# Kernel tuning notes

Measured on AMD Instinct MI355X. Metric: run time of the kernel, lower is better.

The kernel has to match this reference:

```python
import jax, jax.numpy as jnp
from jax import lax
import numpy as np


D_MODEL = 1024
BATCH = 4
SEQ = 4096
DEPTH = 4

D_MIX = D_MODEL
D_CONV = D_MIX // 4
D_CONF = D_MIX // 4
D_DN = D_MIX // 2
DN_HEADS = 4
DN_HEAD_DIM = D_DN // DN_HEADS
SHORT_CONV_W = 3
CONF_CONV_W = 31
DN_CONV_W = 4
DN_CHUNK = 64
D_FF = ((8 * D_MODEL + 3 * 256 - 1) // (3 * 256)) * 256
IN_COLS = 3 * D_CONV + 2 * D_CONF + 4 * D_DN + 2 * DN_HEADS
N_MOD = 6
EPS = 1e-6


def rmsnorm(x, g):
    xf = x.astype(jnp.float32)
    y = xf * lax.rsqrt(jnp.mean(xf * xf, axis=-1, keepdims=True) + EPS)
    return y.astype(x.dtype) * g


def layernorm(x, g, b):
    xf = x.astype(jnp.float32)
    mu = jnp.mean(xf, axis=-1, keepdims=True)
    var = jnp.mean(jnp.square(xf - mu), axis=-1, keepdims=True)
    return ((xf - mu) * lax.rsqrt(var + 1e-5)).astype(x.dtype) * g + b


def causal_dwconv(x, w):
    K, C = w.shape
    xp = jnp.pad(x, ((0, 0), (K - 1, 0), (0, 0)))
    return lax.conv_general_dilated(xp, w[:, None, :].astype(x.dtype), window_strides=(1,), padding='VALID',
                                    dimension_numbers=('NWC', 'WIO', 'NWC'), feature_group_count=C)


def l2norm(x):
    return x * lax.rsqrt(jnp.sum(x * x, axis=-1, keepdims=True) + EPS)


def chunk_gated_delta_rule(q, k, v, g, beta):
    Bsz, T, H, Dk = q.shape
    C = DN_CHUNK
    N = T // C
    def to_chunks(t):
        return t.reshape(Bsz, N, C, H, -1).transpose(0, 3, 1, 2, 4)
    q = to_chunks(q) * (Dk ** -0.5)
    k = to_chunks(k)
    v = to_chunks(v)
    beta = beta.reshape(Bsz, N, C, H).transpose(0, 3, 1, 2)
    g = jnp.cumsum(g.reshape(Bsz, N, C, H).transpose(0, 3, 1, 2), axis=-1)
    causal = jnp.tril(jnp.ones((C, C), dtype=bool))
    strict = jnp.tril(jnp.ones((C, C), dtype=bool), -1)
    diff = g[..., :, None] - g[..., None, :]
    decay = jnp.where(causal, jnp.exp(jnp.where(causal, diff, 0.0)), 0.0)
    k_beta = k * beta[..., None]
    v_beta = v * beta[..., None]
    Lm = jnp.where(strict, jnp.einsum('bhncd,bhnsd->bhncs', k_beta, k) * decay, 0.0)
    eye = jnp.eye(C, dtype=q.dtype)
    Tm = lax.linalg.triangular_solve(eye + Lm, jnp.broadcast_to(eye, Lm.shape), left_side=True,
                                     lower=True, unit_diagonal=True)
    u = jnp.einsum('bhncs,bhnse->bhnce', Tm, v_beta)
    w = jnp.einsum('bhncs,bhnsd->bhncd', Tm, k_beta * jnp.exp(g)[..., None])
    qk = jnp.where(causal, jnp.einsum('bhncd,bhnsd->bhncs', q, k) * decay, 0.0)

    def step(S, inp):
        q_i, k_i, u_i, w_i, g_i, qk_i = inp
        v_new = u_i - jnp.einsum('bhcd,bhde->bhce', w_i, S)
        o = (jnp.einsum('bhcd,bhde->bhce', q_i * jnp.exp(g_i)[..., None], S)
             + jnp.einsum('bhcs,bhse->bhce', qk_i, v_new))
        g_last = g_i[..., -1]
        S = (S * jnp.exp(g_last)[..., None, None]
             + jnp.einsum('bhcd,bhce->bhde', k_i * jnp.exp(g_last[..., None] - g_i)[..., None], v_new))
        return S, o

    xs = tuple(jnp.moveaxis(t, 2, 0) for t in (q, k, u, w, g, qk))
    S0 = jnp.zeros((Bsz, H, Dk, v.shape[-1]), jnp.float32)
    _, o = lax.scan(step, S0, xs)
    return o.transpose(1, 0, 3, 2, 4).reshape(Bsz, T, H, -1)


def setup_inputs(seed: int = 0) -> dict:
    key = jax.random.key(seed)
    ks = jax.random.split(key, 24)
    f32 = jnp.float32
    def nrm(k, shape, scale):
        return jax.random.normal(k, shape, f32) * scale
    L, D = DEPTH, D_MODEL
    dt = jax.random.uniform(ks[13], (L, DN_HEADS), f32, minval=1e-3, maxval=0.1)
    return {
        'x': nrm(ks[0], (BATCH, SEQ, D), 1.0),
        'c': nrm(ks[1], (BATCH, D), 1.0),
        'w_ada': nrm(ks[2], (L, D, N_MOD * D), 0.5 * D ** -0.5),
        'b_ada': nrm(ks[3], (L, N_MOD * D), 0.02),
        'norm_mix_g': 1.0 + nrm(ks[4], (L, D), 0.02),
        'norm_ffn_g': 1.0 + nrm(ks[5], (L, D), 0.02),
        'w_in': nrm(ks[6], (L, D, IN_COLS), D ** -0.5),
        'conv_a_w': nrm(ks[7], (L, SHORT_CONV_W, D_CONV), SHORT_CONV_W ** -0.5),
        'conf_dw_w': nrm(ks[8], (L, CONF_CONV_W, D_CONF), CONF_CONV_W ** -0.5),
        'conf_dw_b': nrm(ks[9], (L, D_CONF), 0.02),
        'conf_ln_g': 1.0 + nrm(ks[10], (L, D_CONF), 0.02),
        'conf_ln_b': nrm(ks[11], (L, D_CONF), 0.02),
        'dn_conv_w': nrm(ks[12], (L, DN_CONV_W, 3 * D_DN), DN_CONV_W ** -0.5),
        'dn_a_log': jnp.log(jax.random.uniform(ks[14], (L, DN_HEADS), f32, minval=1.0, maxval=16.0)),
        'dn_dt_bias': dt + jnp.log(-jnp.expm1(-dt)),
        'dn_norm_g': 1.0 + nrm(ks[15], (L, DN_HEAD_DIM), 0.02),
        'w_out': nrm(ks[16], (L, D_MIX, D), D_MIX ** -0.5),
        'w_ffn_in': nrm(ks[17], (L, D, 2 * D_FF), D ** -0.5),
        'w_ffn_out': nrm(ks[18], (L, D_FF, D), D_FF ** -0.5),
        'final_norm_g': 1.0 + nrm(ks[19], (D,), 0.02),
    }


def reference(x, c, w_ada, b_ada, norm_mix_g, norm_ffn_g, w_in, conv_a_w, conf_dw_w, conf_dw_b,
              conf_ln_g, conf_ln_b, dn_conv_w, dn_a_log, dn_dt_bias, dn_norm_g, w_out,
              w_ffn_in, w_ffn_out, final_norm_g):
    Bsz, T, _ = x.shape
    c_act = jax.nn.silu(c)
    sizes = [D_CONV] * 3 + [D_CONF] * 2 + [D_DN] * 4 + [DN_HEADS] * 2
    split_idx = np.cumsum(sizes)[:-1].tolist()
    for l in range(DEPTH):
        mod = (c_act @ w_ada[l] + b_ada[l])[:, None, :]
        sh1, sc1, g1, sh2, sc2, g2 = jnp.split(mod, N_MOD, axis=-1)

        h = rmsnorm(x, norm_mix_g[l]) * (1.0 + sc1) + sh1
        proj = h @ w_in[l]
        (a_b, a_c, a_v, b_a, b_g, c_q, c_k, c_v, c_z, c_alpha, c_beta) = jnp.split(proj, split_idx, axis=-1)

        y_a = a_b * causal_dwconv(a_c * a_v, conv_a_w[l])

        u = b_a * jax.nn.sigmoid(b_g)
        u = causal_dwconv(u, conf_dw_w[l]) + conf_dw_b[l]
        y_b = jax.nn.silu(layernorm(u, conf_ln_g[l], conf_ln_b[l]))

        qkv = jax.nn.silu(causal_dwconv(jnp.concatenate([c_q, c_k, c_v], axis=-1), dn_conv_w[l]))
        q, k, v = jnp.split(qkv.astype(jnp.float32), 3, axis=-1)
        q = l2norm(q.reshape(Bsz, T, DN_HEADS, DN_HEAD_DIM))
        k = l2norm(k.reshape(Bsz, T, DN_HEADS, DN_HEAD_DIM))
        v = v.reshape(Bsz, T, DN_HEADS, DN_HEAD_DIM)
        gdec = -jnp.exp(dn_a_log[l].astype(jnp.float32)) * jax.nn.softplus(
            c_alpha.astype(jnp.float32) + dn_dt_bias[l].astype(jnp.float32))
        beta = jax.nn.sigmoid(c_beta.astype(jnp.float32))
        o = chunk_gated_delta_rule(q, k, v, gdec, beta).astype(x.dtype)
        z = c_z.reshape(Bsz, T, DN_HEADS, DN_HEAD_DIM)
        y_c = (rmsnorm(o, dn_norm_g[l]) * jax.nn.silu(z)).reshape(Bsz, T, D_DN)

        mix = jnp.concatenate([y_a, y_b, y_c], axis=-1) @ w_out[l]
        x = x + g1 * mix

        h = rmsnorm(x, norm_ffn_g[l]) * (1.0 + sc2) + sh2
        gate, up = jnp.split(h @ w_ffn_in[l], 2, axis=-1)
        x = x + g2 * ((jax.nn.silu(gate) * up) @ w_ffn_out[l])
    return rmsnorm(x, final_norm_g)
```

## Files before the change

### kernel.hip

```cpp
#include <hip/hip_runtime.h>
#include <hip/hip_cooperative_groups.h>
#include <cstdio>
namespace cg = cooperative_groups;

#ifndef ONE_LAUNCH
#define ONE_LAUNCH 1
#endif
#ifndef REPEAT_MASK
#define REPEAT_MASK 0
#endif

#define LAS __attribute__((address_space(3)))
typedef unsigned short bf16_t;
typedef short bf16x8 __attribute__((ext_vector_type(8)));
typedef float f32x4 __attribute__((ext_vector_type(4)));
typedef float f32x2 __attribute__((ext_vector_type(2)));
typedef unsigned u32x4 __attribute__((ext_vector_type(4)));
typedef unsigned u32x2 __attribute__((ext_vector_type(2)));
typedef __bf16 nbf16x2 __attribute__((ext_vector_type(2)));

constexpr int MTOK = 16384, DM = 1024, NL = 4, NB = 4, SEQ = 4096;
constexpr int NIN = 3336, NINP = 3584, DFF = 2816, NF1 = 2 * DFF, NMOD = 6 * DM;
constexpr int LDS_BYTES = 131072 + 64 + 6144 + 17408, LDS_BAR_OFF = 131072, LDS_CW_OFF = 131072 + 64, LDS_TF_OFF = LDS_CW_OFF + 6144;
constexpr int NPH = 1 + 9 * NL + 1;

constexpr size_t SZ_WIN = (size_t)NL * NINP * DM * 2, SZ_WOUT = (size_t)NL * DM * DM * 2, SZ_WF1 = (size_t)NL * NF1 * DM * 2, SZ_WF2 = (size_t)NL * DM * DFF * 2;
constexpr size_t WS_WIN = 0, WS_WOUT = WS_WIN + SZ_WIN, WS_WF1 = WS_WOUT + SZ_WOUT, WS_WF2 = WS_WF1 + SZ_WF1;
constexpr size_t WS_MOD = WS_WF2 + SZ_WF2;
constexpr size_t WS_ALAST = WS_MOD + (size_t)NL * NB * NMOD * 4;
constexpr size_t WS_H = WS_ALAST + 4096;
constexpr size_t WS_YCAT = WS_H + (size_t)MTOK * DM * 2;
constexpr size_t WS_PROJ = WS_YCAT + (size_t)MTOK * DM * 2;
constexpr int ITEM_BYTES = 90112, OFF_W = 0, OFF_Q = 16384, OFF_KT = 32768, OFF_QK = 49152, OFF_U = 57344;
constexpr size_t WS_DELTA = WS_PROJ + (size_t)MTOK * NINP * 2;
constexpr size_t WS_BAR = WS_DELTA + (size_t)1024 * ITEM_BYTES;
constexpr size_t WS_END = WS_BAR + 16384;

struct P {
    const float *x, *c, *w_ada, *b_ada, *norm_mix_g, *norm_ffn_g, *w_in, *conv_a_w, *conf_dw_w, *conf_dw_b, *conf_ln_g, *conf_ln_b,
        *dn_conv_w, *dn_a_log, *dn_dt_bias, *dn_norm_g, *w_out, *w_ffn_in, *w_ffn_out, *final_norm_g;
    float* out; unsigned char* ws; int ph_lo, ph_hi;
};

__device__ __forceinline__ float bf2f(bf16_t v) { return __uint_as_float(((unsigned)v) << 16); }
__device__ __forceinline__ unsigned pk2(float a, float b) { f32x2 v = {a, b}; nbf16x2 r = __builtin_convertvector(v, nbf16x2); return __builtin_bit_cast(unsigned, r); }
__device__ __forceinline__ bf16_t f2bf(float a) { return (bf16_t)(pk2(a, 0.f) & 0xffffu); }
__device__ __forceinline__ float lo16(unsigned w) { return __uint_as_float(w << 16); }
__device__ __forceinline__ float hi16(unsigned w) { return __uint_as_float(w & 0xffff0000u); }
__device__ __forceinline__ float sigmoid_f(float v) { return __builtin_amdgcn_rcpf(1.f + __expf(-v)); }
__device__ __forceinline__ float silu_f(float v) { return v * sigmoid_f(v); }
__device__ __forceinline__ float wave_sum(float v) {
#pragma unroll
    for (int o = 32; o; o >>= 1) v += __shfl_xor(v, o);
    return v;
}
__device__ __forceinline__ void unpack8(const u32x4 w, float (&f)[8]) {
    f[0] = lo16(w.x); f[1] = hi16(w.x); f[2] = lo16(w.y); f[3] = hi16(w.y); f[4] = lo16(w.z); f[5] = hi16(w.z); f[6] = lo16(w.w); f[7] = hi16(w.w);
}
__device__ __forceinline__ u32x4 pack8(const float (&f)[8]) { u32x4 w; w.x = pk2(f[0], f[1]); w.y = pk2(f[2], f[3]); w.z = pk2(f[4], f[5]); w.w = pk2(f[6], f[7]); return w; }
#define MFMA16(a, b, c) __builtin_amdgcn_mfma_f32_16x16x32_bf16((a), (b), (c), 0, 0, 0)

namespace pg8 {
constexpr int BM = 256, BK = 64, HALF = 128, HTB = HALF * BK * 2, STAGE_BYTES = 8 * HTB, NXCD = 8, WGM = 8;
__host__ __device__ __forceinline__ int lds_byte(int r, int c) { const int st = (r >> 4) * 2 + (c >> 5), rr = r & 15, cc = c & 31, ob = rr * 64 + cc * 2; return st * 1024 + (ob ^ (((ob >> 9) & 1) << 5)); }
__host__ __device__ __forceinline__ void stage_rc(int b, int& R, int& C) { const int st = b / 1024, sb = b % 1024, swz = sb ^ (((sb >> 9) & 1) << 5); R = (st >> 1) * 16 + swz / 64; C = (st & 1) * 32 + (swz % 64) / 2; }
__host__ __device__ __forceinline__ int perm32(int rho) { const int n = rho >> 4, i = rho & 15; return 8 * (i >> 2) + 4 * n + (i & 3); }
struct Unit { int pm, pn; };
struct Gemm { const bf16_t* A; const bf16_t* Bt; int M, N, K; };
struct StaticOrder {
    int nM, nN, nwg, G, c;
    __device__ void init(int M, int N, int G_, int c_) { nM = M / BM; nN = N / BM; nwg = nM * nN; G = G_; c = c_; }
    __device__ bool next(int i, Unit& u) const {
        const long L = (long)i * G + c; if (L >= nwg) return false;
        int wgid = (int)L; { const int q = nwg / NXCD, r = nwg % NXCD, xcd = wgid % NXCD, off = wgid / NXCD; wgid = (xcd < r ? xcd * (q + 1) : r * (q + 1) + (xcd - r) * q) + off; }
        const int nig = WGM * nN, gid = wgid / nig, fm = gid * WGM, gsz = (nM - fm) < WGM ? (nM - fm) : WGM;
        u.pm = fm + ((wgid % nig) % gsz); u.pn = (wgid % nig) / gsz; return true;
    }
};

struct EpiProj {
    static constexpr bool PERM = true;
    bf16_t* O; int ldc;
    __device__ __forceinline__ void operator()(const f32x4 (&acc)[2][2][4][2], const Unit& u, int wr, int wc, int fr, int fq) const {
        const int row0 = u.pm * BM + wr * 64 + fr, col0 = u.pn * BM + wc * 32 + 8 * fq;
#pragma unroll
        for (int ai = 0; ai < 2; ++ai)
#pragma unroll
            for (int m = 0; m < 4; ++m) { bf16_t* rowp = O + (size_t)(row0 + ai * HALF + m * 16) * ldc + col0;
#pragma unroll
                for (int bj = 0; bj < 2; ++bj) { const f32x4 v0 = acc[ai][bj][m][0], v1 = acc[ai][bj][m][1];
                    u32x4 w; w.x = pk2(v0[0], v0[1]); w.y = pk2(v0[2], v0[3]); w.z = pk2(v1[0], v1[1]); w.w = pk2(v1[2], v1[3]);
                    *(u32x4*)(rowp + bj * HALF) = w; } }
    }
};
struct EpiSwiGLU {
    static constexpr bool PERM = true;
    bf16_t* O;
    __device__ __forceinline__ void operator()(const f32x4 (&acc)[2][2][4][2], const Unit& u, int wr, int wc, int fr, int fq) const {
        const int row0 = u.pm * BM + wr * 64 + fr, col0 = u.pn * HALF + wc * 32 + 8 * fq;
#pragma unroll
        for (int ai = 0; ai < 2; ++ai)
#pragma unroll
            for (int m = 0; m < 4; ++m) {
                const f32x4 g0 = acc[ai][0][m][0], g1 = acc[ai][0][m][1], u0 = acc[ai][1][m][0], u1 = acc[ai][1][m][1];
                float v[8];
#pragma unroll
                for (int i = 0; i < 4; ++i) { v[i] = silu_f(g0[i]) * u0[i]; v[4 + i] = silu_f(g1[i]) * u1[i]; }
                *(u32x4*)(O + (size_t)(row0 + ai * HALF + m * 16) * DFF + col0) = pack8(v);
            }
    }
};
struct EpiResid {
    static constexpr bool PERM = false;
    const float* base; float* out; const float* gate;
    __device__ __forceinline__ void operator()(const f32x4 (&acc)[2][2][4][2], const Unit& u, int wr, int wc, int fr, int fq) const {
        const int row0 = u.pm * BM + wr * 64 + fr, col0 = u.pn * BM + wc * 32 + 4 * fq;
        const float* gp = gate + (size_t)(u.pm >> 4) * NMOD + col0;
        f32x4 gv[2][2];
#pragma unroll
// ... 107 lines not shown
#undef PG8_STAGE
#undef PG8_LDA
#undef PG8_LDB
#undef PG8_MMA
#undef PG8_WAIT_V
#undef PG8_WAIT_L
#undef PG8_BAR
#undef PG8_SCHED
}
}

__device__ __forceinline__ void prep_transposes(const int tidx, const P& p, LAS unsigned char* L, int l0, int l1, int blk, int nblk);
__device__ __forceinline__ void phase_prep(const int tidx, const P& p, LAS unsigned char* L) {
    const int tid = tidx;
    constexpr int NADA = NL * 96, TPL = 3264, TOTAL = NADA + NL * TPL;
    float* mod = (float*)(p.ws + WS_MOD);
    for (int it = blockIdx.x; it < NADA; it += gridDim.x) {
        __syncthreads();
        {
            const int l = it / 96, n0 = (it % 96) * 64;
            LAS float* cact = (LAS float*)L;
            LAS float* red = cact + 4096;
            for (int i = tid; i < 4096; i += 512) cact[i] = silu_f(p.c[i]);
            __syncthreads();
            const int kg = tid >> 6, nn = tid & 63;
            const float* w = p.w_ada + ((size_t)l * DM + kg * 128) * NMOD + n0 + nn;
            float a0 = 0.f, a1 = 0.f, a2 = 0.f, a3 = 0.f;
#pragma unroll 8
            for (int k = 0; k < 128; ++k) { const float wv = w[(size_t)k * NMOD]; const int kk = kg * 128 + k;
                a0 += cact[kk] * wv; a1 += cact[1024 + kk] * wv; a2 += cact[2048 + kk] * wv; a3 += cact[3072 + kk] * wv; }
            red[(kg * 4 + 0) * 64 + nn] = a0; red[(kg * 4 + 1) * 64 + nn] = a1; red[(kg * 4 + 2) * 64 + nn] = a2; red[(kg * 4 + 3) * 64 + nn] = a3;
            __syncthreads();
            if (tid < 256) { const int b = tid >> 6; float s = p.b_ada[l * NMOD + n0 + nn];
#pragma unroll
                for (int k2 = 0; k2 < 8; ++k2) s += red[(k2 * 4 + b) * 64 + nn];
                mod[(size_t)(l * NB + b) * NMOD + n0 + nn] = s; }
        }
    }
    prep_transposes(tidx, p, L, 0, 1, blockIdx.x, gridDim.x);
}
__device__ __forceinline__ void prep_transposes(const int tidx, const P& p, LAS unsigned char* L, int l0, int l1, int blk, int nblk) {
    const int tid = tidx;
    constexpr int TPL = 3264;
    for (int it0 = l0 * TPL + blk * 4; it0 < l1 * TPL; it0 += nblk * 4) {
        __syncthreads();
        bf16_t* dstp[4]; int kd[4];
#pragma unroll
        for (int tt = 0; tt < 4; ++tt) {
            const int j = it0 + tt, l = j / TPL; int r = j % TPL;
            const float* src; bf16_t* dst; int Ns, Nvalid, Kd, k0, ns0, nd0;
            if (r < 896) { const int kt = r / 56, nt = r % 56; src = p.w_in + (size_t)l * DM * NIN; Ns = NIN; Nvalid = NIN; Kd = DM; k0 = kt * 64; nd0 = nt * 64;
                ns0 = (nd0 < 2816) ? nd0 : ((nd0 < 3072) ? 3328 + (nd0 - 2816) : 2816 + (nd0 - 3072));
                dst = (bf16_t*)(p.ws + WS_WIN) + (size_t)l * NINP * DM; }
            else if (r < 1152) { r -= 896; const int kt = r / 16, nt = r % 16; src = p.w_out + (size_t)l * DM * DM; Ns = DM; Nvalid = DM; Kd = DM; k0 = kt * 64; nd0 = nt * 64; ns0 = nd0;
                dst = (bf16_t*)(p.ws + WS_WOUT) + (size_t)l * DM * DM; }
            else if (r < 2560) { r -= 1152; const int kt = r / 88, nt = r % 88; src = p.w_ffn_in + (size_t)l * DM * NF1; Ns = NF1; Nvalid = NF1; Kd = DM; k0 = kt * 64; nd0 = nt * 64;
                const int pn = nd0 >> 8, half = (nd0 >> 7) & 1, sub = nd0 & 127; ns0 = half * DFF + pn * 128 + sub;
                dst = (bf16_t*)(p.ws + WS_WF1) + (size_t)l * NF1 * DM; }
            else { r -= 2560; const int kt = r / 16, nt = r % 16; src = p.w_ffn_out + (size_t)l * DFF * DM; Ns = DM; Nvalid = DM; Kd = DFF; k0 = kt * 64; nd0 = nt * 64; ns0 = nd0;
                dst = (bf16_t*)(p.ws + WS_WF2) + (size_t)l * DM * DFF; }
            LAS float* tile = (LAS float*)L + tt * (64 * 65);
            const int kk = tid >> 4, c4 = (tid & 15) * 4;
            f32x4 v0 = {0.f, 0.f, 0.f, 0.f}, v1 = {0.f, 0.f, 0.f, 0.f};
            if (ns0 + c4 < Nvalid) { v0 = *(const f32x4*)(src + (size_t)(k0 + kk) * Ns + ns0 + c4); v1 = *(const f32x4*)(src + (size_t)(k0 + kk + 32) * Ns + ns0 + c4); }
            tile[kk * 65 + c4 + 0] = v0[0]; tile[kk * 65 + c4 + 1] = v0[1]; tile[kk * 65 + c4 + 2] = v0[2]; tile[kk * 65 + c4 + 3] = v0[3];
            tile[(kk + 32) * 65 + c4 + 0] = v1[0]; tile[(kk + 32) * 65 + c4 + 1] = v1[1]; tile[(kk + 32) * 65 + c4 + 2] = v1[2]; tile[(kk + 32) * 65 + c4 + 3] = v1[3];
            dstp[tt] = dst + (size_t)nd0 * Kd + k0; kd[tt] = Kd;
        }
        __syncthreads();
#pragma unroll
        for (int tt = 0; tt < 4; ++tt) {
            LAS float* tile = (LAS float*)L + tt * (64 * 65);
            const int nn = tid >> 3, k8 = (tid & 7) * 8; float f[8];
#pragma unroll
            for (int i = 0; i < 8; ++i) f[i] = tile[(k8 + i) * 65 + nn];
            *(u32x4*)(dstp[tt] + (size_t)nn * kd[tt] + k8) = pack8(f);
        }
    }
}

__device__ __forceinline__ void phase_norm(const int tidx, const float* xin, const float* g, const float* modl, int shoff, int scoff, bf16_t* hout) {
    const int wave = tidx >> 6, lane = tidx & 63;
    constexpr int NR = 4;
    for (int row0 = (blockIdx.x * 8 + wave) * NR; row0 < MTOK; row0 += gridDim.x * 8 * NR) {
        const int b = row0 >> 12;
        f32x4 v[NR][4], gg[4], sc[4], sh[4];
#pragma unroll
        for (int rr = 0; rr < NR; ++rr)
#pragma unroll
            for (int i = 0; i < 4; ++i) v[rr][i] = *(const f32x4*)(xin + (size_t)(row0 + rr) * DM + i * 256 + lane * 4);
#pragma unroll
        for (int i = 0; i < 4; ++i) { const int k = i * 256 + lane * 4;
            gg[i] = *(const f32x4*)(g + k); sc[i] = *(const f32x4*)(modl + (size_t)b * NMOD + scoff + k); sh[i] = *(const f32x4*)(modl + (size_t)b * NMOD + shoff + k); }
#pragma unroll
        for (int rr = 0; rr < NR; ++rr) {
            float ss = 0.f;
#pragma unroll
            for (int i = 0; i < 4; ++i) ss += v[rr][i][0] * v[rr][i][0] + v[rr][i][1] * v[rr][i][1] + v[rr][i][2] * v[rr][i][2] + v[rr][i][3] * v[rr][i][3];
            ss = wave_sum(ss);
            const float rinv = rsqrtf(ss * (1.f / DM) + 1e-6f);
#pragma unroll
            for (int i = 0; i < 4; ++i) { const int k = i * 256 + lane * 4;
                const f32x4 y = v[rr][i] * rinv * gg[i] * (sc[i] + 1.f) + sh[i];
                u32x2 w; w.x = pk2(y[0], y[1]); w.y = pk2(y[2], y[3]);
                *(u32x2*)(hout + (size_t)(row0 + rr) * DM + k) = w; }
        }
    }
}
__device__ __forceinline__ void phase_final(const int tidx, float* x, const float* g) {
    const int wave = tidx >> 6, lane = tidx & 63;
    constexpr int NR = 4;
    for (int row0 = (blockIdx.x * 8 + wave) * NR; row0 < MTOK; row0 += gridDim.x * 8 * NR) {
        f32x4 v[NR][4], gg[4];
#pragma unroll
        for (int rr = 0; rr < NR; ++rr)
#pragma unroll
            for (int i = 0; i < 4; ++i) v[rr][i] = *(const f32x4*)(x + (size_t)(row0 + rr) * DM + i * 256 + lane * 4);
#pragma unroll
        for (int i = 0; i < 4; ++i) gg[i] = *(const f32x4*)(g + i * 256 + lane * 4);
#pragma unroll
        for (int rr = 0; rr < NR; ++rr) {
            float ss = 0.f;
#pragma unroll
            for (int i = 0; i < 4; ++i) ss += v[rr][i][0] * v[rr][i][0] + v[rr][i][1] * v[rr][i][1] + v[rr][i][2] * v[rr][i][2] + v[rr][i][3] * v[rr][i][3];
            ss = wave_sum(ss);
            const float rinv = rsqrtf(ss * (1.f / DM) + 1e-6f);
#pragma unroll
            for (int i = 0; i < 4; ++i) *(f32x4*)(x + (size_t)(row0 + rr) * DM + i * 256 + lane * 4) = v[rr][i] * rinv * gg[i];
        }
    }
}

__device__ __forceinline__ void phase_dprep(const int tidx, const P& p, int l, LAS unsigned char* L) {
    LAS bf16_t* Qn = (LAS bf16_t*)(L + 0);
    LAS bf16_t* Kn = (LAS bf16_t*)(L + 17408);
    LAS bf16_t* KbgT = (LAS bf16_t*)(L + 34816);
    LAS bf16_t* KtlT = (LAS bf16_t*)(L + 53248);
    LAS bf16_t* VbT = (LAS bf16_t*)(L + 71680);
    LAS float* Lm = (LAS float*)(L + 90112);
    LAS bf16_t* Tm = (LAS bf16_t*)(L + 107520);
    LAS bf16_t* QKm = (LAS bf16_t*)(L + 116736);
    LAS float* gcs = (LAS float*)(L + 125952);
    LAS float* betas = gcs + 64;
    LAS float* cwl = (LAS float*)(L + LDS_CW_OFF);
    LAS float* Tf = (LAS float*)(L + LDS_TF_OFF);
    const bf16_t* proj = (const bf16_t*)(p.ws + WS_PROJ);
    float* alast = (float*)(p.ws + WS_ALAST);
    u32x4 rawA[7], rawB[7]; float cwreg[4], alpha_r = 0.f, beta_r = 0.f;
#define DP_ISSUE(it_, tid_) do { const int h_ = (it_) & 3, n_ = ((it_) >> 2) & 63, t0_ = ((it_) >> 8) * SEQ + n_ * 64; \
        const int tk0_ = (((tid_) >> 4) & 15) * 4, d0_ = ((tid_) & 15) * 8; \
        _Pragma("unroll") for (int rr = 0; rr < 7; ++rr) { const int pos = n_ * 64 + tk0_ - 3 + rr; \
            rawA[rr] = (u32x4){0u, 0u, 0u, 0u}; rawB[rr] = (u32x4){0u, 0u, 0u, 0u}; \
            if (pos >= 0) { const bf16_t* pr = proj + (size_t)(t0_ + tk0_ - 3 + rr) * NINP + 1280 + h_ * 128 + d0_; \
                rawA[rr] = *(const u32x4*)(pr + ((tid_) >> 8) * 512); \
                if ((tid_) < 256) rawB[rr] = *(const u32x4*)(pr + 1024); } } \
        if ((tid_) < 384) { _Pragma("unroll") for (int j = 0; j < 4; ++j) cwreg[j] = p.dn_conv_w[(size_t)(l * 4 + j) * 1536 + ((tid_) >> 7) * 512 + h_ * 128 + ((tid_) & 127)]; } \
        if (((tid_) >> 6) == 7) { const bf16_t* pr = proj + (size_t)(t0_ + ((tid_) & 63)) * NINP; alpha_r = bf2f(pr[2816 + h_]); beta_r = bf2f(pr[2820 + h_]); } } while (0)
    if ((int)blockIdx.x < 1024) DP_ISSUE((int)blockIdx.x, tidx);
    for (int item = blockIdx.x; item < 1024; item += gridDim.x) {
        __syncthreads();
        int tid = tidx; asm volatile("" : "+v"(tid));
        const int lane = tid & 63, wave = tid >> 6, r = lane & 15, q = lane >> 4;
        const int h = item & 3, n = (item >> 2) & 63, b = item >> 8;
        const int t0 = b * SEQ + n * 64;
        unsigned char* itp = p.ws + WS_DELTA + (size_t)item * ITEM_BYTES;
        const int run = (tid >> 4) & 15, d0 = (tid & 15) * 8, tk0 = run * 4, whichA = tid >> 8;
        if (tid < 384) {
// ... 303 lines not shown
            _Pragma("unroll") for (int f = 0; f < 8; ++f) g1[f] = Wf[((f >> 1) * 4 + 2 + (f & 1)) * 64];            \
            bf16x8 Sb[4]; \
            _Pragma("unroll") for (int kb = 0; kb < 4; ++kb) { u32x4 w; w.x = pk2(S[2 * kb][0], S[2 * kb][1]); w.y = pk2(S[2 * kb][2], S[2 * kb][3]); w.z = pk2(S[2 * kb + 1][0], S[2 * kb + 1][1]); w.w = pk2(S[2 * kb + 1][2], S[2 * kb + 1][3]); \
                Sb[kb] = __builtin_bit_cast(bf16x8, w); } \
            f32x4 Pv[4], O[4]; \
            _Pragma("unroll") for (int tb = 0; tb < 4; ++tb) { Pv[tb] = (f32x4){0.f, 0.f, 0.f, 0.f}; O[tb] = (f32x4){0.f, 0.f, 0.f, 0.f}; } \
            SB_; \
            _Pragma("unroll") for (int f = 0; f < 8; ++f) Pv[f >> 1] = MFMA16(g0[f], Sb[f & 1], Pv[f >> 1]); \
            _Pragma("unroll") for (int f = 0; f < 8; ++f) g0[f] = Qf[((f >> 1) * 4 + (f & 1)) * 64]; \
            SB_; \
            _Pragma("unroll") for (int f = 0; f < 8; ++f) Pv[f >> 1] = MFMA16(g1[f], Sb[2 + (f & 1)], Pv[f >> 1]); \
            _Pragma("unroll") for (int f = 0; f < 8; ++f) g1[f] = Qf[((f >> 1) * 4 + 2 + (f & 1)) * 64]; \
            _Pragma("unroll") for (int tb = 0; tb < 4; ++tb) Uv[tb] = Uf[tb * 64]; \
            SB_; \
            _Pragma("unroll") for (int f = 0; f < 8; ++f) O[f >> 1] = MFMA16(g0[f], Sb[f & 1], O[f >> 1]); \
            _Pragma("unroll") for (int f = 0; f < 8; ++f) g0[f] = Kf[(f * 2) * 64];                                  \
            SB_; \
            _Pragma("unroll") for (int f = 0; f < 8; ++f) O[f >> 1] = MFMA16(g1[f], Sb[2 + (f & 1)], O[f >> 1]); \
            _Pragma("unroll") for (int f = 0; f < 8; ++f) g1[f] = Kf[(f * 2 + 1) * 64];                              \
            _Pragma("unroll") for (int tb = 0; tb < 4; ++tb) Pv[tb] = Uv[tb] - Pv[tb]; \
            bf16x8 Vb[2]; \
            _Pragma("unroll") for (int kb = 0; kb < 2; ++kb) { u32x4 w; w.x = pk2(Pv[2 * kb][0], Pv[2 * kb][1]); w.y = pk2(Pv[2 * kb][2], Pv[2 * kb][3]); w.z = pk2(Pv[2 * kb + 1][0], Pv[2 * kb + 1][1]); w.w = pk2(Pv[2 * kb + 1][2], Pv[2 * kb + 1][3]); \
                Vb[kb] = __builtin_bit_cast(bf16x8, w); } \
            _Pragma("unroll") for (int db = 0; db < 8; ++db) S[db] = S[db] * al; \
            SB_; \
            _Pragma("unroll") for (int f = 0; f < 8; ++f) S[f] = MFMA16(g0[f], Vb[0], S[f]); \
            _Pragma("unroll") for (int f = 0; f < 8; ++f) if (f != 1 && f != 3) g0[f] = QKf[f * 64];                  \
            SB_; \
            _Pragma("unroll") for (int f = 0; f < 8; ++f) S[f] = MFMA16(g1[f], Vb[1], S[f]); \
            SB_; \
            _Pragma("unroll") for (int f = 0; f < 8; ++f) if (f != 1 && f != 3) O[f >> 1] = MFMA16(g0[f], Vb[f & 1], O[f >> 1]); \
            bf16_t* op = obuf + (size_t)(b * SEQ + (n_) * 64 + 4 * q) * DM + 512 + h * 128 + 16 * s + r; \
            _Pragma("unroll") for (int tb = 0; tb < 4; ++tb) \
                _Pragma("unroll") for (int j = 0; j < 4; ++j) op[(size_t)(16 * tb + j) * DM] = f2bf(O[tb][j]); \
        } while (0)
#define SCAN_BAR() do { asm volatile("s_waitcnt lgkmcnt(0)" ::: "memory"); __builtin_amdgcn_s_barrier(); asm volatile("" ::: "memory"); } while (0)
    LAS unsigned char* buf0 = L; LAS unsigned char* buf1 = L + SCAN_BUF;
    if (wave == 0) {
        const float al_all = alast[(b * 64 + lane) * 4 + h];
        f32x4 S[8];
#pragma unroll
        for (int i = 0; i < 8; ++i) S[i] = (f32x4){0.f, 0.f, 0.f, 0.f};
        SCAN_BAR();
        __builtin_amdgcn_s_setprio(3);
#pragma unroll 1
        for (int n = 0; n < 64; n += 2) {
            SCAN_COMPUTE(buf0, n);
            SCAN_BAR();
            SCAN_COMPUTE(buf1, n + 1);
            SCAN_BAR();
        }
        __builtin_amdgcn_s_setprio(0);
    } else {
        const int ct = tid - 64;
        const int off8 = (ct < 256) ? (OFF_U + s * 4096 + ct * 16) : ((ct - 256) * 16);
        const unsigned char* dlb = dl + (size_t)((b * 64) * 4 + h) * ITEM_BYTES;
        u32x4 R0[9], R1[9], R2[9], R3[9];
#define SCAN_LOAD(regs, n_) do { const int nn_ = ((n_) < 64) ? (n_) : 63; const unsigned char* itp_ = dlb + (size_t)nn_ * (4 * ITEM_BYTES); \
        _Pragma("unroll") for (int i_ = 0; i_ < 8; ++i_) regs[i_] = *(const u32x4*)(itp_ + (ct + 448 * i_) * 16); \
        regs[8] = *(const u32x4*)(itp_ + off8); __builtin_amdgcn_sched_barrier(0); } while (0)
#define SCAN_STORE(regs, buf_) do { _Pragma("unroll") for (int i_ = 0; i_ < 9; ++i_) *(LAS u32x4*)((buf_) + (ct + 448 * i_) * 16) = regs[i_]; } while (0)
        SCAN_LOAD(R0, 0); SCAN_LOAD(R1, 1); SCAN_LOAD(R2, 2); SCAN_LOAD(R3, 3);
        SCAN_STORE(R0, buf0);
        SCAN_BAR();
#pragma unroll 1
        for (int n = 0; n < 64; n += 4) {
            SCAN_LOAD(R0, n + 4); SCAN_STORE(R1, buf1); SCAN_BAR();
            SCAN_LOAD(R1, n + 5); SCAN_STORE(R2, buf0); SCAN_BAR();
            SCAN_LOAD(R2, n + 6); SCAN_STORE(R3, buf1); SCAN_BAR();
            SCAN_LOAD(R3, n + 7); SCAN_STORE(R0, buf0); SCAN_BAR();
        }
    }
#undef SCAN_COMPUTE
#undef SB_
#undef SCAN_BAR
#undef SCAN_LOAD
#undef SCAN_STORE
}

__device__ __forceinline__ void phase_onorm(const int tidx, const P& p, int l) {
    const bf16_t* proj = (const bf16_t*)(p.ws + WS_PROJ); bf16_t* ycat = (bf16_t*)(p.ws + WS_YCAT);
    const int sub = tidx & 15, d0 = sub * 8;
    const f32x4 g0 = *(const f32x4*)(p.dn_norm_g + l * 128 + d0), g1 = *(const f32x4*)(p.dn_norm_g + l * 128 + d0 + 4);
    for (int unit0 = (blockIdx.x * 32 + (tidx >> 4)) * 2; unit0 < MTOK * 4; unit0 += gridDim.x * 64) {
        u32x4 orw[2], zr[2];
#pragma unroll
        for (int uu = 0; uu < 2; ++uu) { const int t = (unit0 + uu) >> 2, h = (unit0 + uu) & 3;
            orw[uu] = *(const u32x4*)(ycat + (size_t)t * DM + 512 + h * 128 + d0);
            zr[uu] = *(const u32x4*)(proj + (size_t)t * NINP + 3072 + h * 128 + d0); }
#pragma unroll
        for (int uu = 0; uu < 2; ++uu) { const int t = (unit0 + uu) >> 2, h = (unit0 + uu) & 3;
            float o[8]; unpack8(orw[uu], o);
            float ss = 0.f;
#pragma unroll
            for (int i = 0; i < 8; ++i) ss += o[i] * o[i];
            ss += __shfl_xor(ss, 1); ss += __shfl_xor(ss, 2); ss += __shfl_xor(ss, 4); ss += __shfl_xor(ss, 8);
            const float rinv = rsqrtf(ss * (1.f / 128.f) + 1e-6f);
            float z[8]; unpack8(zr[uu], z);
            float y[8];
#pragma unroll
            for (int i = 0; i < 4; ++i) { y[i] = o[i] * rinv * g0[i] * silu_f(z[i]); y[4 + i] = o[4 + i] * rinv * g1[i] * silu_f(z[4 + i]); }
            *(u32x4*)(ycat + (size_t)t * DM + 512 + h * 128 + d0) = pack8(y); }
    }
}

#define XB_TMO      128
#define XB_XCNT(j)  (256  + 64 * (j))
#define XB_XSUB(j)  (1280 + 64 * (j))
#define XB_XGEN(j)  (2304 + 64 * (j))
#define XB_TOP      3328
#define XB_TOPGEN   3392
#define XCD_BAR_WORDS 3456
#define XB_SPIN_CAP (1u << 22)
__device__ __forceinline__ unsigned xb_ld(unsigned* p)              { return __hip_atomic_load(p, __ATOMIC_RELAXED, __HIP_MEMORY_SCOPE_AGENT); }
__device__ __forceinline__ unsigned xb_add(unsigned* p, unsigned v) { return __hip_atomic_fetch_add(p, v, __ATOMIC_RELAXED, __HIP_MEMORY_SCOPE_AGENT); }
__device__ __forceinline__ unsigned xb_xcc_id() { return (unsigned)__builtin_amdgcn_s_getreg((3 << 11) | 20) & 0xFu; }
#define XB_SPIN(cond, bar) do { unsigned _sp = 0; while (cond) { __builtin_amdgcn_s_sleep(1); \
    if ((++_sp & 255u) == 0u) { if (xb_ld(&(bar)[XB_TMO])) break; if (_sp > XB_SPIN_CAP) { atomicAdd(&(bar)[XB_TMO], 1u); break; } } } } while (0)
struct XcdBarrier { unsigned* bar; unsigned x; volatile LAS unsigned* st; };
__device__ __forceinline__ XcdBarrier xcd_barrier_post(unsigned* bar, volatile LAS unsigned* st) {
    XcdBarrier b; b.bar = bar; b.x = xb_xcc_id(); b.st = st;
    if (threadIdx.x == 0) (void)xb_add(&bar[XB_XCNT(b.x)], 1u);
    return b;
}
__device__ __forceinline__ void xcd_barrier_complete(unsigned* bar, unsigned x, unsigned& nloc, unsigned& nx) {
    const unsigned G = gridDim.x * gridDim.y * gridDim.z;
    unsigned sum, cnt, mine, sp = 0u;
    for (;;) {
        sum = 0u; cnt = 0u; mine = 0u;
#pragma unroll
        for (unsigned j = 0; j < 16; ++j) { const unsigned c = xb_ld(&bar[XB_XCNT(j)]); sum += c; cnt += (c > 0u) ? 1u : 0u; mine = (j == x) ? c : mine; }
        if (sum == G) break;
        __builtin_amdgcn_s_sleep(1);
        if ((++sp & 255u) == 0u) { if (xb_ld(&bar[XB_TMO])) break; if (sp > XB_SPIN_CAP) { atomicAdd(&bar[XB_TMO], 1u); break; } }
    }
    nloc = mine > 0u ? mine : 1u; nx = cnt > 0u ? cnt : 1u;
}
__device__ __forceinline__ void xcd_barrier(const XcdBarrier& b) {
    asm volatile("s_waitcnt vmcnt(0)" ::: "memory");
    __syncthreads();
    if (threadIdx.x == 0) {
        unsigned* bar = b.bar;
        __builtin_amdgcn_s_waitcnt(0);
        unsigned nloc = b.st[0], nx = b.st[1];
        if (nloc == 0u) { xcd_barrier_complete(bar, b.x, nloc, nx); b.st[0] = nloc; b.st[1] = nx; }
        const unsigned old = xb_add(&bar[XB_XSUB(b.x)], 1u);
        const unsigned gen = old / nloc;
        if (old + 1u == (gen + 1u) * nloc) {
            __builtin_amdgcn_fence(__ATOMIC_RELEASE, "agent");
            asm volatile("s_waitcnt vmcnt(0)" ::: "memory");
            const unsigned og = xb_add(&bar[XB_TOP], 1u);
            const unsigned tg = og / nx;
            if (og + 1u == (tg + 1u) * nx) xb_add(&bar[XB_TOPGEN], 1u);
            else XB_SPIN(xb_ld(&bar[XB_TOPGEN]) == tg, bar);
            __builtin_amdgcn_fence(__ATOMIC_ACQUIRE, "agent");
            xb_add(&bar[XB_XGEN(b.x)], 1u);
            asm volatile("s_waitcnt vmcnt(0)" ::: "memory");
        } else {
            XB_SPIN(xb_ld(&bar[XB_XGEN(b.x)]) == gen, bar);
            __builtin_amdgcn_fence(__ATOMIC_ACQUIRE, "agent");
            asm volatile("s_waitcnt vmcnt(0)" ::: "memory");
        }
    }
    __syncthreads();
}

template <int KIND>
__device__ __forceinline__ void run_kind(const int tidx, const P& p, int l, LAS unsigned char* L) {
    const float* modl = (const float*)(p.ws + WS_MOD) + (size_t)l * NB * NMOD;
    bf16_t* hbuf = (bf16_t*)(p.ws + WS_H); bf16_t* ycat = (bf16_t*)(p.ws + WS_YCAT); bf16_t* proj = (bf16_t*)(p.ws + WS_PROJ);
    const float* xin = (l == 0) ? p.x : p.out;
    if constexpr (KIND == 0) phase_prep(tidx, p, L);
    if constexpr (KIND == 1) phase_norm(tidx, xin, p.norm_mix_g + l * DM, modl, 0, DM, hbuf);
    if constexpr (KIND == 2) { pg8::Gemm g{hbuf, (const bf16_t*)(p.ws + WS_WIN) + (size_t)l * NINP * DM, MTOK, 3072, DM}; pg8::StaticOrder S; S.init(MTOK, 3072, gridDim.x, blockIdx.x);
        pg8::EpiProj E{proj, NINP}; pg8::gemm_phase<pg8::EpiProj>(tidx, L, g, S, E); }
    if constexpr (KIND == 3) phase_dprep(tidx, p, l, L);
    if constexpr (KIND == 4) phase_scan(tidx, p, l, L);
    if constexpr (KIND == 5) phase_onorm(tidx, p, l);
    if constexpr (KIND == 6) { pg8::Gemm g{ycat, (const bf16_t*)(p.ws + WS_WOUT) + (size_t)l * DM * DM, MTOK, DM, DM}; pg8::StaticOrder S; S.init(MTOK, DM, gridDim.x, blockIdx.x);
        pg8::EpiResid E{xin, p.out, modl + 2 * DM}; pg8::gemm_phase<pg8::EpiResid>(tidx, L, g, S, E); }
    if constexpr (KIND == 7) phase_norm(tidx, p.out, p.norm_ffn_g + l * DM, modl, 3 * DM, 4 * DM, hbuf);
    if constexpr (KIND == 8) { pg8::Gemm g{hbuf, (const bf16_t*)(p.ws + WS_WF1) + (size_t)l * NF1 * DM, MTOK, NF1, DM}; pg8::StaticOrder S; S.init(MTOK, NF1, gridDim.x, blockIdx.x);
        pg8::EpiSwiGLU E{proj}; pg8::gemm_phase<pg8::EpiSwiGLU>(tidx, L, g, S, E);
        const int rem = S.nwg % (int)gridDim.x;
        if (l + 1 < NL && rem != 0 && (int)blockIdx.x >= rem) prep_transposes(tidx, p, L, l + 1, l + 2, (int)blockIdx.x - rem, (int)gridDim.x - rem); }
    if constexpr (KIND == 9) { pg8::Gemm g{proj, (const bf16_t*)(p.ws + WS_WF2) + (size_t)l * DM * DFF, MTOK, DM, DFF}; pg8::StaticOrder S; S.init(MTOK, DM, gridDim.x, blockIdx.x);
        pg8::EpiResid E{p.out, p.out, modl + 5 * DM}; pg8::gemm_phase<pg8::EpiResid>(tidx, L, g, S, E); }
    if constexpr (KIND == 10) phase_final(tidx, p.out, p.final_norm_g);
}
__host__ __device__ inline void phase_decode(int ph, int& kind, int& l) {
    if (ph == 0) { kind = 0; l = 0; } else if (ph == NPH - 1) { kind = 10; l = 0; } else { l = (ph - 1) / 9; kind = 1 + (ph - 1) % 9; }
}

#if ONE_LAUNCH
__global__ void __launch_bounds__(512, 2) hymba_fwd(P p) {
    extern __shared__ __attribute__((aligned(16))) unsigned char lds_raw[];
    LAS unsigned char* L = (LAS unsigned char*)lds_raw;
    cg::grid_group grid = cg::this_grid();
    if (threadIdx.x < 16) ((LAS unsigned*)(L + LDS_BAR_OFF))[threadIdx.x] = 0u;
    __syncthreads();
    const XcdBarrier bar = xcd_barrier_post((unsigned*)(p.ws + WS_BAR), (volatile LAS unsigned*)(L + LDS_BAR_OFF));
    for (int ph = p.ph_lo; ph < p.ph_hi; ++ph) {
        if (p.ph_hi > NPH) grid.sync();
        if (ph > p.ph_lo) xcd_barrier(bar);
        int kind, l; phase_decode(ph, kind, l);
        int tidx = threadIdx.x; asm volatile("" : "+v"(tidx));
#if REPEAT_MASK
        if ((REPEAT_MASK >> kind) & 1) {
            switch (kind) { case 1: run_kind<1>(tidx, p, l, L); break; case 2: run_kind<2>(tidx, p, l, L); break; case 3: run_kind<3>(tidx, p, l, L); break; case 4: run_kind<4>(tidx, p, l, L); break;
                case 5: run_kind<5>(tidx, p, l, L); break; case 7: run_kind<7>(tidx, p, l, L); break; case 8: run_kind<8>(tidx, p, l, L); break; default: break; }
            __syncthreads();
        }
#endif
        switch (kind) {
        case 0: run_kind<0>(tidx, p, l, L); break; case 1: run_kind<1>(tidx, p, l, L); break; case 2: run_kind<2>(tidx, p, l, L); break; case 3: run_kind<3>(tidx, p, l, L); break;
        case 4: run_kind<4>(tidx, p, l, L); break; case 5: run_kind<5>(tidx, p, l, L); break; case 6: run_kind<6>(tidx, p, l, L); break; case 7: run_kind<7>(tidx, p, l, L); break;
        case 8: run_kind<8>(tidx, p, l, L); break; case 9: run_kind<9>(tidx, p, l, L); break; default: run_kind<10>(tidx, p, l, L); break;
        }
    }
}
#define LAUNCH_FN(kind) ((const void*)hymba_fwd)
#else
template <int KIND> __global__ void __launch_bounds__(512, 2) hymba_ph(P p) {
    extern __shared__ __attribute__((aligned(16))) unsigned char lds_raw[];
    run_kind<KIND>((int)threadIdx.x, p, p.ph_hi, (LAS unsigned char*)lds_raw);
}
static const void* ph_fn(int kind) {
    switch (kind) { case 0: return (const void*)hymba_ph<0>; case 1: return (const void*)hymba_ph<1>; case 2: return (const void*)hymba_ph<2>; case 3: return (const void*)hymba_ph<3>;
        case 4: return (const void*)hymba_ph<4>; case 5: return (const void*)hymba_ph<5>; case 6: return (const void*)hymba_ph<6>; case 7: return (const void*)hymba_ph<7>;
        case 8: return (const void*)hymba_ph<8>; case 9: return (const void*)hymba_ph<9>; default: return (const void*)hymba_ph<10>; }
}
#define LAUNCH_FN(kind) ph_fn(kind)
#endif

extern "C" void kernel_launch(void* const* d_in, const int* in_sizes, int n_in, void* d_out, int out_size, void* d_ws, size_t ws_size, hipStream_t stream) {
    static int grid = 0;
    if (grid == 0) {
        if (n_in != 20 || out_size != MTOK * DM || ws_size < WS_END) { fprintf(stderr, "kernel_launch: unexpected problem (n_in %d out %d ws %zu need %zu)\n", n_in, out_size, ws_size, (size_t)WS_END); grid = -1; return; }
        int dev = 0, cus = 0, per_cu = 0;
        (void)hipGetDevice(&dev); (void)hipDeviceGetAttribute(&cus, hipDeviceAttributeMultiprocessorCount, dev);
        for (int k = 0; k <= 10; ++k)
            if (hipFuncSetAttribute(LAUNCH_FN(k), hipFuncAttributeMaxDynamicSharedMemorySize, LDS_BYTES) != hipSuccess) { fprintf(stderr, "kernel_launch: hipFuncSetAttribute failed\n"); grid = -1; return; }
#if ONE_LAUNCH
        if (hipOccupancyMaxActiveBlocksPerMultiprocessor(&per_cu, (const void*)hymba_fwd, 512, LDS_BYTES) != hipSuccess || per_cu < 1) { fprintf(stderr, "kernel_launch: occupancy query failed (%d)\n", per_cu); (void)hipGetLastError(); per_cu = 1; }
#else
        per_cu = 1;
#endif
        grid = cus * per_cu;
        if (grid < SCAN_BLOCKS + 32) { fprintf(stderr, "kernel_launch: grid %d too small\n", grid); grid = -1; return; }
    }
    if (grid < 0) return;
    P p{};
    const float** pp = (const float**)&p;
    for (int i = 0; i < 20; ++i) pp[i] = (const float*)d_in[i];
    p.out = (float*)d_out; p.ws = (unsigned char*)d_ws;
#if ONE_LAUNCH
    p.ph_lo = 0; p.ph_hi = NPH;
    if (hipMemsetAsync((unsigned char*)d_ws + WS_BAR, 0, 16384, stream) != hipSuccess) { fprintf(stderr, "kernel_launch: memset of the barrier words failed\n"); return; }
    void* args[] = {&p};
    hipError_t e = hipLaunchCooperativeKernel((const void*)hymba_fwd, dim3(grid), dim3(512), args, LDS_BYTES, stream);
    if (e != hipSuccess) fprintf(stderr, "cooperative launch failed: %s (grid %d)\n", hipGetErrorString(e), grid);
#else
    for (int ph = 0; ph < NPH; ++ph) { int kind, l; phase_decode(ph, kind, l); p.ph_lo = kind; p.ph_hi = l; void* args[] = {&p};
        (void)hipLaunchKernel(ph_fn(kind), dim3(grid), dim3(512), args, LDS_BYTES, stream); }
#endif
}
```

Before: 2.622 ms.

## Use XCD-local barriers at phase seams with XCD-aligned row ownership

Phases for the norm and output-norm get a fixed row assignment when the grid is 256 blocks, so each block works on rows whose producer and consumer sit on the same XCD. This lets selected phase seams (kinds 2 and 6-9) use a barrier that only synchronises the blocks of one XCD instead of the whole grid. A startup check builds a block-to-XCD table and turns the local path on only if the layout matches the expected 32 blocks by 8 XCDs. The goal is to cut global barrier latency. The risk is a correctness hazard if any data crossing those seams is actually produced on another XCD.

```diff
diff --git a/kernel.hip b/kernel.hip
--- a/kernel.hip
+++ b/kernel.hip
@@ -34,7 +34,7 @@
 constexpr int ITEM_BYTES = 90112, OFF_W = 0, OFF_Q = 16384, OFF_KT = 32768, OFF_QK = 49152, OFF_U = 57344;
 constexpr size_t WS_DELTA = WS_PROJ + (size_t)MTOK * NINP * 2;
 constexpr size_t WS_BAR = WS_DELTA + (size_t)1024 * ITEM_BYTES;
-constexpr size_t WS_END = WS_BAR + 16384;
+constexpr size_t WS_END = WS_BAR + 32768;
 
 struct P {
     const float *x, *c, *w_ada, *b_ada, *norm_mix_g, *norm_ffn_g, *w_in, *conv_a_w, *conf_dw_w, *conf_dw_b, *conf_ln_g, *conf_ln_b,
@@ -308,7 +308,12 @@
 __device__ __forceinline__ void phase_norm(const int tidx, const float* xin, const float* g, const float* modl, int shoff, int scoff, bf16_t* hout) {
     const int wave = tidx >> 6, lane = tidx & 63;
     constexpr int NR = 4;
-    for (int row0 = (blockIdx.x * 8 + wave) * NR; row0 < MTOK; row0 += gridDim.x * 8 * NR) {
+    const bool own = (gridDim.x == 256);
+    const int rbeg = (((int)blockIdx.x & 7) * 8) * 256 + ((int)blockIdx.x >> 3) * 64;
+    for (int it = 0; ; ++it) {
+        int row0;
+        if (own) { if (it >= 8 / NR) break; row0 = rbeg + wave * 8 + it * NR; }
+        else { row0 = ((int)blockIdx.x * 8 + wave) * NR + it * (int)gridDim.x * 8 * NR; if (row0 >= MTOK) break; }
         const int b = row0 >> 12;
         f32x4 v[NR][4], gg[4], sc[4], sh[4];
 #pragma unroll
@@ -778,7 +783,12 @@
     const bf16_t* proj = (const bf16_t*)(p.ws + WS_PROJ); bf16_t* ycat = (bf16_t*)(p.ws + WS_YCAT);
     const int sub = tidx & 15, d0 = sub * 8;
     const f32x4 g0 = *(const f32x4*)(p.dn_norm_g + l * 128 + d0), g1 = *(const f32x4*)(p.dn_norm_g + l * 128 + d0 + 4);
-    for (int unit0 = (blockIdx.x * 32 + (tidx >> 4)) * 2; unit0 < MTOK * 4; unit0 += gridDim.x * 64) {
+    const bool own = (gridDim.x == 256);
+    const int tbeg = (((int)blockIdx.x & 7) * 8) * 256 + ((int)blockIdx.x >> 3) * 64;
+    for (int it = 0; ; ++it) {
+        int unit0;
+        if (own) { if (it >= 4) break; unit0 = (tbeg + (tidx >> 4) * 2 + (it >> 1)) * 4 + (it & 1) * 2; }
+        else { unit0 = ((int)blockIdx.x * 32 + (tidx >> 4)) * 2 + it * (int)gridDim.x * 64; if (unit0 >= MTOK * 4) break; }
         u32x4 orw[2], zr[2];
 #pragma unroll
         for (int uu = 0; uu < 2; ++uu) { const int t = (unit0 + uu) >> 2, h = (unit0 + uu) & 3;
@@ -861,6 +871,26 @@
     __syncthreads();
 }
 
+#define XB_LSUB(j)  (4096 + 64 * (j))
+#define XB_LGEN(j)  (5120 + 64 * (j))
+#define XB_TABLE    6144
+__device__ __forceinline__ void xcd_barrier_local(const XcdBarrier& b) {
+    asm volatile("s_waitcnt vmcnt(0)" ::: "memory");
+    __syncthreads();
+    if (threadIdx.x == 0) {
+        unsigned* bar = b.bar;
+        __builtin_amdgcn_s_waitcnt(0);
+        const unsigned nloc = b.st[0];
+        const unsigned old = xb_add(&bar[XB_LSUB(b.x)], 1u);
+        const unsigned gen = old / nloc;
+        if (old + 1u == (gen + 1u) * nloc) xb_add(&bar[XB_LGEN(b.x)], 1u);
+        else XB_SPIN(xb_ld(&bar[XB_LGEN(b.x)]) == gen, bar);
+        __builtin_amdgcn_fence(__ATOMIC_ACQUIRE, "agent");
+        asm volatile("s_waitcnt vmcnt(0)" ::: "memory");
+    }
+    __syncthreads();
+}
+
 template <int KIND>
 __device__ __forceinline__ void run_kind(const int tidx, const P& p, int l, LAS unsigned char* L) {
     const float* modl = (const float*)(p.ws + WS_MOD) + (size_t)l * NB * NMOD;
@@ -896,10 +926,26 @@
     if (threadIdx.x < 16) ((LAS unsigned*)(L + LDS_BAR_OFF))[threadIdx.x] = 0u;
     __syncthreads();
     const XcdBarrier bar = xcd_barrier_post((unsigned*)(p.ws + WS_BAR), (volatile LAS unsigned*)(L + LDS_BAR_OFF));
+    if (threadIdx.x == 0) ((unsigned*)(p.ws + WS_BAR))[XB_TABLE + blockIdx.x] = bar.x + 1u;
+    {
+        xcd_barrier(bar);
+        int okv = (gridDim.x == 256);
+        unsigned* tab = (unsigned*)(p.ws + WS_BAR) + XB_TABLE;
+        if (okv && threadIdx.x < 256) { const unsigned v = xb_ld(tab + threadIdx.x), r8 = xb_ld(tab + (threadIdx.x & 7));
+            okv = (v != 0u) && (v == r8);
+            if (threadIdx.x < 8) for (unsigned u = 0; u < threadIdx.x; ++u) okv &= (xb_ld(tab + u) != v);
+            if (threadIdx.x == 0) okv &= (bar.st[0] == 32u) && (bar.st[1] == 8u); }
+        const int allok = __syncthreads_and(okv);
+        if (threadIdx.x == 0) ((volatile LAS unsigned*)(L + LDS_BAR_OFF))[4] = allok ? 1u : 0u;
+        __syncthreads();
+    }
     for (int ph = p.ph_lo; ph < p.ph_hi; ++ph) {
         if (p.ph_hi > NPH) grid.sync();
-        if (ph > p.ph_lo) xcd_barrier(bar);
         int kind, l; phase_decode(ph, kind, l);
+        if (ph > p.ph_lo) {
+            const bool local_seam = (kind == 2 || (kind >= 6 && kind <= 9));
+            if (local_seam && ((volatile LAS unsigned*)(L + LDS_BAR_OFF))[4] != 0u) xcd_barrier_local(bar); else xcd_barrier(bar);
+        }
         int tidx = threadIdx.x; asm volatile("" : "+v"(tidx));
 #if REPEAT_MASK
         if ((REPEAT_MASK >> kind) & 1) {
@@ -952,7 +998,7 @@
     p.out = (float*)d_out; p.ws = (unsigned char*)d_ws;
 #if ONE_LAUNCH
     p.ph_lo = 0; p.ph_hi = NPH;
-    if (hipMemsetAsync((unsigned char*)d_ws + WS_BAR, 0, 16384, stream) != hipSuccess) { fprintf(stderr, "kernel_launch: memset of the barrier words failed\n"); return; }
+    if (hipMemsetAsync((unsigned char*)d_ws + WS_BAR, 0, 32768, stream) != hipSuccess) { fprintf(stderr, "kernel_launch: memset of the barrier words failed\n"); return; }
     void* args[] = {&p};
     hipError_t e = hipLaunchCooperativeKernel((const void*)hymba_fwd, dim3(grid), dim3(512), args, LDS_BYTES, stream);
     if (e != hipSuccess) fprintf(stderr, "cooperative launch failed: %s (grid %d)\n", hipGetErrorString(e), grid);
```

Measured after the change: 2.595 ms. Within noise of the previous version (-1.0%).
